# Kernel tuning notes

Hardware: AMD Instinct MI355X
Metric: run time of the kernel (lower is better)

Reference implementation:

```python
import jax
import jax.numpy as jnp
from jax import lax

D_MODEL = 2048
BATCH = 4
SEQ = 2048
DEPTH = 4

GRID_W = 64
CTX_LEN = 256
N_MIXERS = 3
EXPAND = 2
D_INNER = EXPAND * D_MODEL
HEAD_DIM = 128
N_HEADS = D_INNER // HEAD_DIM
WIN_H = 8
WIN_W = 16
RPB_H = 2 * WIN_H - 1
RPB_W = 2 * WIN_W - 1
POOL_SIZES = (2, 4, 8, 16)
N_POOL_GROUPS = len(POOL_SIZES)
POOL_GROUP = D_INNER // N_POOL_GROUPS
HGRN_HEADS = D_INNER // HEAD_DIM
HGRN_KDIM = 128
FORGET_DIM = HGRN_HEADS * HGRN_KDIM
CHUNK = 32
N_NA = (DEPTH + 2) // 3
N_POOL = (DEPTH + 1) // 3
N_HGRN = DEPTH // 3
EPS = 1e-6
MOD_STD = 0.5


def rmsnorm(x, g):
    xf = x.astype(jnp.float32)
    y = xf * lax.rsqrt(jnp.mean(xf * xf, axis=-1, keepdims=True) + EPS)
    return (y * g.astype(jnp.float32)).astype(x.dtype)


def _heads(t):
    b, n, _ = t.shape
    return t.reshape(b, n, -1, HEAD_DIM).transpose(0, 2, 1, 3)


def na_mixer(h, hc, w_in, rpb, w_out, need_ctx):
    B, T, _ = h.shape
    rows = T // GRID_W
    wh = min(WIN_H, rows)
    q, k, v, z = jnp.split(h @ w_in, 4, axis=-1)
    qc, kc, vc, zc = jnp.split(hc @ w_in, 4, axis=-1)
    sc = HEAD_DIM ** -0.5
    grid = (B, N_HEADS, rows, GRID_W, HEAD_DIM)
    qg = (_heads(q) * sc).reshape(grid)
    kg = _heads(k).reshape(grid)
    vg = _heads(v).reshape(grid)
    kch, vch = _heads(kc), _heads(vc)
    col = jnp.arange(GRID_W)
    c0 = jnp.clip(col - WIN_W // 2, 0, GRID_W - WIN_W)
    dcol = col[None, :] - col[:, None]
    col_in = (col[None, :] >= c0[:, None]) & (col[None, :] < c0[:, None] + WIN_W)
    rpb_c = rpb[:, :, jnp.clip(dcol, -(WIN_W - 1), WIN_W - 1) + (WIN_W - 1)]
    n_lat = wh * GRID_W

    def row_block(args):
        r, q_r = args
        r0 = jnp.clip(r - wh // 2, 0, rows - wh)
        k_b = lax.dynamic_slice_in_dim(kg, r0, wh, axis=2)
        v_b = lax.dynamic_slice_in_dim(vg, r0, wh, axis=2)
        drow = r0 + jnp.arange(wh) - r + (WIN_H - 1)
        bias = jnp.take(rpb_c, drow, axis=1).transpose(0, 2, 1, 3)
        s_lat = jnp.einsum('bhqd,bhrkd->bhqrk', q_r, k_b).astype(jnp.float32) + bias.astype(jnp.float32)
        s_lat = jnp.where(col_in[:, None, :], s_lat, -jnp.inf).reshape(B, N_HEADS, GRID_W, n_lat)
        s_ctx = jnp.einsum('bhqd,bhmd->bhqm', q_r, kch).astype(jnp.float32)
        p = jax.nn.softmax(jnp.concatenate([s_lat, s_ctx], axis=-1), axis=-1).astype(v_b.dtype)
        p_lat = p[..., :n_lat].reshape(B, N_HEADS, GRID_W, wh, GRID_W)
        return (jnp.einsum('bhqrk,bhrkd->bhqd', p_lat, v_b)
                + jnp.einsum('bhqm,bhmd->bhqd', p[..., n_lat:], vch))

    o = lax.map(row_block, (jnp.arange(rows), qg.transpose(2, 0, 1, 3, 4)))
    o = o.transpose(1, 0, 3, 2, 4).reshape(B, T, D_INNER)
    y = (o * jax.nn.silu(z)) @ w_out
    yc = None
    if need_ctx:
        qch = _heads(qc) * sc
        pc = jax.nn.softmax(jnp.einsum('bhqd,bhkd->bhqk', qch, kch).astype(jnp.float32), axis=-1)
        oc = jnp.einsum('bhqk,bhkd->bhqd', pc.astype(vch.dtype), vch)
        oc = oc.transpose(0, 2, 1, 3).reshape(B, -1, D_INNER)
        yc = (oc * jax.nn.silu(zc)) @ w_out
    return y, yc


def centred_mean(u, w):
    T = u.shape[1]
    cs = jnp.cumsum(u.astype(jnp.float32), axis=1)
    cs = jnp.pad(cs, ((0, 0), (1, 0), (0, 0)))
    t = jnp.arange(T)
    lo = jnp.clip(t - w // 2, 0, T)
    hi = jnp.clip(t + w - w // 2, 0, T)
    cnt = (hi - lo).astype(jnp.float32)
    return ((cs[:, hi] - cs[:, lo]) / cnt[None, :, None]).astype(u.dtype)


def _pool_branch(t, w_in, w_grp, scale, w_out):
    u, z = jnp.split(t @ w_in, 2, axis=-1)
    ug = u.reshape(u.shape[0], u.shape[1], N_POOL_GROUPS, POOL_GROUP)
    pooled = jnp.stack([centred_mean(ug[:, :, g, :], POOL_SIZES[g]) for g in range(N_POOL_GROUPS)], axis=2) - ug
    y = jnp.einsum('btgc,gce->btge', pooled, w_grp).reshape(u.shape) * scale
    return (y * jax.nn.silu(z)) @ w_out


def pool_mixer(h, hc, w_in, w_grp, scale, w_out, need_ctx):
    y = _pool_branch(h, w_in, w_grp, scale, w_out)
    yc = _pool_branch(hc, w_in, w_grp, scale, w_out) if need_ctx else None
    return y, yc


def hgrn_scan(q, k, v, logf, s0):
    B, H, N, _ = q.shape
    dv = v.shape[-1]
    nc = N // CHUNK

    def chunks(t):
        return t.astype(jnp.float32).reshape(B, H, nc, CHUNK, t.shape[-1]).transpose(2, 0, 1, 3, 4)

    lower = jnp.tril(jnp.ones((CHUNK, CHUNK), dtype=bool))[:, :, None]

    def step(S, inp):
        qc, kc, vc, lf = inp
        b = jnp.cumsum(lf, axis=2)
        diff = b[:, :, :, None, :] - b[:, :, None, :, :]
        decay = jnp.exp(jnp.where(lower, diff, -jnp.inf))
        att = jnp.einsum('bhtsk,bhsk->bhts', qc[:, :, :, None, :] * decay, kc)
        o = jnp.einsum('bhts,bhsv->bhtv', att, vc) + jnp.einsum('bhtk,bhkv->bhtv', qc * jnp.exp(b), S)
        b_end = b[:, :, -1:, :]
        S = (jnp.exp(b_end[:, :, 0, :])[..., None] * S
             + jnp.einsum('bhsk,bhsv->bhkv', kc * jnp.exp(b_end - b), vc))
        return S, o

    S, o = lax.scan(step, s0, (chunks(q), chunks(k), chunks(v), chunks(logf)))
    return o.transpose(1, 2, 0, 3, 4).reshape(B, H, N, dv), S


def _hgrn_project(t, w_in, lb):
    Bn, N, _ = t.shape
    F = FORGET_DIM
    q, a_f, a_b, v, z = jnp.split(t @ w_in, [F, 2 * F, 3 * F, 3 * F + D_INNER], axis=-1)

    def hd(a, d):
        return a.reshape(Bn, N, HGRN_HEADS, d).transpose(0, 2, 1, 3)

    f_f = lb[0] + (1.0 - lb[0]) * jax.nn.sigmoid(a_f.astype(jnp.float32))
    f_b = lb[1] + (1.0 - lb[1]) * jax.nn.sigmoid(a_b.astype(jnp.float32))
    return (hd(jax.nn.silu(q), HGRN_KDIM), hd(1.0 - f_f, HGRN_KDIM), hd(jnp.log(f_f), HGRN_KDIM),
            hd(1.0 - f_b, HGRN_KDIM), hd(jnp.log(f_b), HGRN_KDIM), hd(v, HEAD_DIM), z)


def _hgrn_out(o, z, g, w_out):
    B, H, N, dv = o.shape
    o = o.transpose(0, 2, 1, 3)
    o = o * lax.rsqrt(jnp.mean(o * o, axis=-1, keepdims=True) + EPS)
    o = (o.reshape(B, N, H * dv) * g.astype(jnp.float32)).astype(z.dtype)
    return (o * jax.nn.silu(z)) @ w_out


def hgrn_mixer(h, hc, layer, w_in, lb_raw, g_norm, w_out, need_ctx):
    probs = jax.nn.softmax(lb_raw.astype(jnp.float32), axis=1)
    lb = (jnp.cumsum(probs, axis=1) - probs[:, :1])[:, layer]
    q, kf, lff, kb, lfb, v, z = _hgrn_project(h, w_in, lb)
    qc, kfc, lffc, kbc, lfbc, vc, zc = _hgrn_project(hc, w_in, lb)
    s0 = jnp.zeros((h.shape[0], HGRN_HEADS, HGRN_KDIM, HEAD_DIM), jnp.float32)

    def flip(t):
        return jnp.flip(t, axis=2)

    oc_f, s_f = hgrn_scan(qc, kfc, vc, lffc, s0)
    oc_b, s_b = hgrn_scan(flip(qc), flip(kbc), flip(vc), flip(lfbc), s0)
    o_f, _ = hgrn_scan(q, kf, v, lff, s_f)
    o_b, _ = hgrn_scan(flip(q), flip(kb), flip(v), flip(lfb), s_b)
    y = _hgrn_out(o_f + flip(o_b), z, g_norm, w_out)
    yc = _hgrn_out(oc_f + flip(oc_b), zc, g_norm, w_out) if need_ctx else None
    return y, yc


def setup_inputs(seed: int = 0) -> dict:
    key = jax.random.key(seed)
    ks = jax.random.split(key, 20)
    f32 = jnp.float32

    def nrm(k, shape, s):
        return jax.random.normal(k, shape, f32) * s

    return {
        'x': nrm(ks[0], (BATCH, SEQ, D_MODEL), 1.0),
        'c': nrm(ks[1], (BATCH, D_MODEL), 1.0),
        'ctx': nrm(ks[2], (BATCH, CTX_LEN, D_MODEL), 1.0),
        'c_ctx': nrm(ks[3], (D_MODEL,), 1.0),
        'w_mod': nrm(ks[4], (DEPTH, D_MODEL, 3 * D_MODEL), MOD_STD * D_MODEL ** -0.5),
        'b_mod': nrm(ks[5], (DEPTH, 3 * D_MODEL), 0.02),
        'g_pre': 1.0 + nrm(ks[6], (DEPTH, D_MODEL), 0.02),
        'g_post': 1.0 + nrm(ks[7], (DEPTH, D_MODEL), 0.02),
        'na_w_in': nrm(ks[8], (N_NA, D_MODEL, 4 * D_INNER), D_MODEL ** -0.5),
        'na_rpb': nrm(ks[9], (N_NA, N_HEADS, RPB_H, RPB_W), 0.1),
        'na_w_out': nrm(ks[10], (N_NA, D_INNER, D_MODEL), D_INNER ** -0.5),
        'pool_w_in': nrm(ks[11], (N_POOL, D_MODEL, 2 * D_INNER), D_MODEL ** -0.5),
        'pool_w_grp': nrm(ks[12], (N_POOL, N_POOL_GROUPS, POOL_GROUP, POOL_GROUP), POOL_GROUP ** -0.5),
        'pool_scale': 1.0 + nrm(ks[13], (N_POOL, D_INNER), 0.02),
        'pool_w_out': nrm(ks[14], (N_POOL, D_INNER, D_MODEL), D_INNER ** -0.5),
        'hgrn_w_in': nrm(ks[15], (N_HGRN, D_MODEL, 3 * FORGET_DIM + 2 * D_INNER), D_MODEL ** -0.5),
        'hgrn_lb': nrm(ks[16], (2, DEPTH, FORGET_DIM), 0.1),
        'hgrn_gnorm': 1.0 + nrm(ks[17], (N_HGRN, D_INNER), 0.02),
        'hgrn_w_out': nrm(ks[18], (N_HGRN, D_INNER, D_MODEL), D_INNER ** -0.5),
    }


def reference(x, c, ctx, c_ctx, w_mod, b_mod, g_pre, g_post, na_w_in, na_rpb, na_w_out,
              pool_w_in, pool_w_grp, pool_scale, pool_w_out, hgrn_w_in, hgrn_lb, hgrn_gnorm, hgrn_w_out):
    xc = ctx
    for i in range(DEPTH):
        kind, j = i % N_MIXERS, i // N_MIXERS
        need_ctx = i < DEPTH - 1
        mod = jax.nn.silu(c) @ w_mod[i] + b_mod[i]
        shift, scale, gate = jnp.split(mod[:, None, :], 3, axis=-1)
        modc = jax.nn.silu(c_ctx) @ w_mod[i] + b_mod[i]
        shift_c, scale_c, gate_c = jnp.split(modc, 3, axis=-1)
        h = rmsnorm(x, g_pre[i]) * (1.0 + scale) + shift
        hc = rmsnorm(xc, g_pre[i]) * (1.0 + scale_c) + shift_c
        if kind == 0:
            y, yc = na_mixer(h, hc, na_w_in[j], na_rpb[j], na_w_out[j], need_ctx)
        elif kind == 1:
            y, yc = pool_mixer(h, hc, pool_w_in[j], pool_w_grp[j], pool_scale[j], pool_w_out[j], need_ctx)
        else:
            y, yc = hgrn_mixer(h, hc, i, hgrn_w_in[j], hgrn_lb, hgrn_gnorm[j], hgrn_w_out[j], need_ctx)
        x = x + gate * rmsnorm(y, g_post[i])
        if need_ctx:
            xc = xc + gate_c * rmsnorm(yc, g_post[i])
    return x
```

## Files before the change

kernel.hip:

```cpp
#ifndef DBG_NL
#define DBG_NL 4
#endif
#include <hip/hip_runtime.h>
#include <hip/hip_cooperative_groups.h>
#include <cstdio>
#include <cstdint>
namespace cg = cooperative_groups;

#define LAS __attribute__((address_space(3)))
typedef unsigned short bf16_t;
typedef short bf16x8 __attribute__((ext_vector_type(8)));
typedef float f32x4 __attribute__((ext_vector_type(4)));
typedef unsigned u32x4 __attribute__((ext_vector_type(4)));
typedef unsigned u32x2 __attribute__((ext_vector_type(2)));

constexpr int DM = 2048, NB = 4, SEQ = 2048, CTX = 256, DI = 4096;
constexpr int MLAT = NB * SEQ, MCTX = NB * CTX, MTOT = MLAT + MCTX;
constexpr float EPS = 1e-6f;
constexpr int NTHR = 512, NWAVES = 8;
constexpr int LDS_BYTES = 147456;

constexpr size_t MiB = 1u << 20;
constexpr size_t WS_MOD = 1 * MiB;
constexpr size_t WS_LB = WS_MOD + 512 * 1024;
constexpr size_t WS_XC = 2 * MiB;
constexpr size_t WS_H = 10 * MiB;
constexpr size_t WS_WIN = 46 * MiB;
constexpr size_t WS_WOUT = 126 * MiB;
constexpr size_t WS_WG = 142 * MiB;
constexpr size_t WS_S0 = 150 * MiB;
constexpr size_t SLOT = 72 * MiB;
constexpr size_t WS_END = WS_S0 + 9 * SLOT;

typedef __bf16 bf2_t __attribute__((ext_vector_type(2)));
__device__ __forceinline__ unsigned pk2(float lo, float hi) { bf2_t v; v.x = (__bf16)lo; v.y = (__bf16)hi; return __builtin_bit_cast(unsigned, v); }
__device__ __forceinline__ float bflo(unsigned w) { return __uint_as_float(w << 16); }
__device__ __forceinline__ float bfhi(unsigned w) { return __uint_as_float(w & 0xffff0000u); }
__device__ __forceinline__ float fast_exp(float x) { return __expf(x); }
__device__ __forceinline__ float silu_f(float x) { return x * __builtin_amdgcn_rcpf(1.0f + __expf(-x)); }
__device__ __forceinline__ float wave_sum(float v) {
#pragma unroll
    for (int o = 1; o < 64; o <<= 1) v += __shfl_xor(v, o);
    return v;
}
#define LDS_WAIT() asm volatile("s_waitcnt lgkmcnt(0)" ::: "memory")
#define LAUNDER_V(x) asm volatile("" : "+v"(x))
#define LAUNDER_S(x) asm volatile("" : "+s"(x))
__device__ __forceinline__ int my_tid() { int t = threadIdx.x; LAUNDER_V(t); return t; }

namespace pg8 {
constexpr int BM = 256, BK = 64, HALF = 128, HTB = HALF * BK * 2, STAGE_BYTES = 8 * HTB, NXCD = 8, WGM = 8;
__device__ __forceinline__ int lds_byte(int r, int c) { const int st = (r >> 4) * 2 + (c >> 5), rr = r & 15, cc = c & 31, ob = rr * 64 + cc * 2; return st * 1024 + (ob ^ (((ob >> 9) & 1) << 5)); }
__device__ __forceinline__ void stage_rc(int b, int& R, int& C) { const int st = b / 1024, sb = b % 1024, swz = sb ^ (((sb >> 9) & 1) << 5); R = (st >> 1) * 16 + swz / 64; C = (st & 1) * 32 + (swz % 64) / 2; }
__device__ __forceinline__ int perm32(int rho) { const int n = rho >> 4, i = rho & 15; return 8 * (i >> 2) + 4 * n + (i & 3); }

struct Job {
    const bf16_t* A; const bf16_t* Bt; int nM, nN; int agdiv; size_t agstride;
    int segw; int acts; void* o0; void* o1; void* o2; void* o3; int ldo;
    const float* aux_f; const bf16_t* aux_b;
    int nt, ksplit, kofs, ostride;
};
__device__ __forceinline__ void job_write(LAS unsigned char* p, const Job& J) {
    *(LAS unsigned long long*)(p + 0) = (unsigned long long)J.A; *(LAS unsigned long long*)(p + 8) = (unsigned long long)J.Bt;
    *(LAS int*)(p + 16) = J.nM; *(LAS int*)(p + 20) = J.nN; *(LAS int*)(p + 24) = J.agdiv; *(LAS int*)(p + 28) = J.ldo;
    *(LAS unsigned long long*)(p + 32) = (unsigned long long)J.agstride; *(LAS int*)(p + 40) = J.segw; *(LAS int*)(p + 44) = J.acts;
    *(LAS unsigned long long*)(p + 48) = (unsigned long long)J.o0; *(LAS unsigned long long*)(p + 56) = (unsigned long long)J.o1;
    *(LAS unsigned long long*)(p + 64) = (unsigned long long)J.o2; *(LAS unsigned long long*)(p + 72) = (unsigned long long)J.o3;
    *(LAS unsigned long long*)(p + 80) = (unsigned long long)J.aux_f; *(LAS unsigned long long*)(p + 88) = (unsigned long long)J.aux_b;
    *(LAS int*)(p + 108) = J.nt; *(LAS int*)(p + 112) = J.ksplit; *(LAS int*)(p + 116) = J.kofs; *(LAS int*)(p + 120) = J.ostride;
}
__device__ __forceinline__ int jl_i(const LAS unsigned char* p) { return __builtin_amdgcn_readfirstlane(*(const LAS int*)p); }
__device__ __forceinline__ unsigned long long jl_p(const LAS unsigned char* p) {
    const unsigned lo = (unsigned)__builtin_amdgcn_readfirstlane(*(const LAS int*)p), hi = (unsigned)__builtin_amdgcn_readfirstlane(*(const LAS int*)(p + 4));
    return ((unsigned long long)hi << 32) | lo;
}
struct Unit { int job, pm, pn, ks, nt; };

__device__ __forceinline__ void decode_tile(int l, int nM, int nN, int& pm, int& pn) {
    const int nwg = nM * nN; int wgid = l;
    { const int q = nwg / NXCD, r = nwg % NXCD, xcd = wgid % NXCD, off = wgid / NXCD; wgid = (xcd < r ? xcd * (q + 1) : r * (q + 1) + (xcd - r) * q) + off; }
    const int nig = WGM * nN, gid = wgid / nig, fm = gid * WGM, gsz = (nM - fm) < WGM ? (nM - fm) : WGM;
    pm = fm + ((wgid % nig) % gsz); pn = (wgid % nig) / gsz;
}

__device__ __forceinline__ void store_bf8(bf16_t* p, const f32x4& v0, const f32x4& v1) {
    u32x4 w; w.x = pk2(v0[0], v0[1]); w.y = pk2(v0[2], v0[3]); w.z = pk2(v1[0], v1[1]); w.w = pk2(v1[2], v1[3]);
    *(u32x4*)p = w;
}

__device__ __forceinline__ void epilogue(const f32x4 (&acc)[2][2][4][2], const LAS unsigned char* jt, const Unit& u, int wr, int wc, int fr_, int fq_) {
    int fr = fr_, fq = fq_; asm volatile("" : "+v"(fr), "+v"(fq));
    const LAS unsigned char* jp = jt + u.job * 128;
    const int segw = jl_i(jp + 40), acts = jl_i(jp + 44);
    const int colt = u.pn * BM; const int seg = colt / segw; const int act = (acts >> (4 * seg)) & 15;
    void* op = (void*)jl_p(jp + 48 + 8 * seg);
    const int col0 = colt - seg * segw + wc * 32 + 8 * fq;
    const int row0 = u.pm * BM + wr * 64 + fr;
    const int ldo = jl_i(jp + 28);
    const float* aux_f = (const float*)jl_p(jp + 80); const bf16_t* aux_b = (const bf16_t*)jl_p(jp + 88);
    if (act <= 2) {
        bf16_t* O = (bf16_t*)op + (size_t)u.ks * jl_i(jp + 120);
#pragma unroll
        for (int ai = 0; ai < 2; ++ai)
#pragma unroll
            for (int m = 0; m < 4; ++m) {
                bf16_t* rowp = O + (size_t)(row0 + ai * HALF + m * 16) * ldo + col0;
#pragma unroll
                for (int bj = 0; bj < 2; ++bj) {
                    f32x4 v0 = acc[ai][bj][m][0], v1 = acc[ai][bj][m][1];
                    if (act == 1) { v0 *= 0.08838834764831845f; v1 *= 0.08838834764831845f; }
                    if (act == 2) {
#pragma unroll
                        for (int j = 0; j < 4; ++j) { v0[j] = silu_f(v0[j]); v1[j] = silu_f(v1[j]); }
                    }
                    store_bf8(rowp + bj * HALF, v0, v1);
                }
            }
    } else if (act == 7) {
        bf16_t* O = (bf16_t*)op;
#pragma unroll
        for (int ai = 0; ai < 2; ++ai)
#pragma unroll
            for (int m = 0; m < 4; ++m) {
                const int token = row0 + ai * HALF + m * 16;
#pragma unroll
                for (int bj = 0; bj < 2; ++bj) {
                    const int col = col0 + bj * HALF, hd = col >> 7, d0 = col & 127;
                    store_bf8(O + ((size_t)(token >> 3) * 32 + hd) * 1024 + (d0 >> 4) * 128 + (token & 7) * 16 + ((d0 >> 3) & 1) * 8, acc[ai][bj][m][0], acc[ai][bj][m][1]);
                }
            }
    } else if (act == 8) {
        bf16_t* O = (bf16_t*)op;
#pragma unroll
        for (int ai = 0; ai < 2; ++ai)
#pragma unroll
            for (int m = 0; m < 4; ++m) {
                const int rr = row0 + ai * HALF + m * 16;
#pragma unroll
                for (int bj = 0; bj < 2; ++bj) {
                    const int t0 = col0 + bj * HALF;
                    store_bf8(O + ((size_t)(t0 >> 3) * 32 + (rr >> 7)) * 1024 + (rr & 127) * 8, acc[ai][bj][m][0], acc[ai][bj][m][1]);
                }
            }
    } else if (act == 3 || act == 4) {
        float* O = (float*)op;
        const float* lbp = aux_f + (act - 3) * 4096 + col0;
#pragma unroll
        for (int bj = 0; bj < 2; ++bj) {
            const f32x4 l0 = *(const f32x4*)(lbp + bj * HALF), l1 = *(const f32x4*)(lbp + bj * HALF + 4);
#pragma unroll
            for (int ai = 0; ai < 2; ++ai)
#pragma unroll
                for (int m = 0; m < 4; ++m) {
                    float* rowp = O + (size_t)(row0 + ai * HALF + m * 16) * ldo + col0 + bj * HALF;
                    f32x4 v0 = acc[ai][bj][m][0], v1 = acc[ai][bj][m][1];
#pragma unroll
                    for (int j = 0; j < 4; ++j) {
                        const float s0 = __builtin_amdgcn_rcpf(1.0f + __expf(-v0[j])), s1 = __builtin_amdgcn_rcpf(1.0f + __expf(-v1[j]));
                        v0[j] = __logf(l0[j] + (1.0f - l0[j]) * s0); v1[j] = __logf(l1[j] + (1.0f - l1[j]) * s1);
                    }
                    *(f32x4*)rowp = v0; *(f32x4*)(rowp + 4) = v1;
                }
        }
    } else if (act == 5) {
        float* O = (float*)op;
#pragma unroll
        for (int ai = 0; ai < 2; ++ai)
#pragma unroll
            for (int m = 0; m < 4; ++m) {
                float* rowp = O + (size_t)(row0 + ai * HALF + m * 16) * ldo + col0;
#pragma unroll
                for (int bj = 0; bj < 2; ++bj) { *(f32x4*)(rowp + bj * HALF) = acc[ai][bj][m][0]; *(f32x4*)(rowp + bj * HALF + 4) = acc[ai][bj][m][1]; }
            }
    } else {
        bf16_t* O = (bf16_t*)op;
#pragma unroll
        for (int bj = 0; bj < 2; ++bj) {
            const f32x4 s0 = *(const f32x4*)(aux_f + col0 + bj * HALF), s1 = *(const f32x4*)(aux_f + col0 + bj * HALF + 4);
#pragma unroll
            for (int ai = 0; ai < 2; ++ai)
#pragma unroll
                for (int m = 0; m < 4; ++m) {
                    const size_t off = (size_t)(row0 + ai * HALF + m * 16) * ldo + col0 + bj * HALF;
                    const u32x4 z = *(const u32x4*)(aux_b + off);
                    f32x4 v0 = acc[ai][bj][m][0] * s0, v1 = acc[ai][bj][m][1] * s1;
                    v0[0] *= bflo(z.x); v0[1] *= bfhi(z.x); v0[2] *= bflo(z.y); v0[3] *= bfhi(z.y);
                    v1[0] *= bflo(z.z); v1[1] *= bfhi(z.z); v1[2] *= bflo(z.w); v1[3] *= bfhi(z.w);
                    store_bf8(O + off, v0, v1);
                }
        }
    }
}

__device__ __forceinline__ bool next_unit(int i, int G, int c, const LAS unsigned char* jt, int n0, int n1, Unit& u) {
    const int L = i * G + c; if (L >= n0 + n1) return false;
    const int job = L < n0 ? 0 : 1; const LAS unsigned char* jp = jt + job * 128;
    const int l = job ? L - n0 : L, ksplit = jl_i(jp + 112);
    u.job = job; u.ks = l % ksplit; u.nt = jl_i(jp + 108); decode_tile(l / ksplit, jl_i(jp + 16), jl_i(jp + 20), u.pm, u.pn);
    return true;
}
__device__ __forceinline__ const char* unit_a(const LAS unsigned char* jt, const Unit& u, size_t tstep) {
    const LAS unsigned char* jp = jt + u.job * 128;
    return (const char*)jl_p(jp + 0) + (size_t)(u.pn / jl_i(jp + 24)) * jl_p(jp + 32) * 2 + (size_t)u.pm * tstep + (size_t)(u.ks * jl_i(jp + 116));
}
__device__ __forceinline__ const char* unit_b(const LAS unsigned char* jt, const Unit& u, size_t tstep) {
    const LAS unsigned char* jp = jt + u.job * 128;
    return (const char*)jl_p(jp + 8) + (size_t)u.pn * tstep + (size_t)(u.ks * jl_i(jp + 116));
}

__device__ __forceinline__ void gemm_phase(LAS unsigned char* lds, const LAS unsigned char* jt, const int K  , const int n0, const int n1, const int G, const int c) {
    int tid_ = threadIdx.x; asm volatile("" : "+v"(tid_));
    const int tid = tid_, wid = __builtin_amdgcn_readfirstlane(tid >> 6), lane = tid & 63, wr = wid >> 2, wc = wid & 3, fr = lane & 15, fq = lane >> 4;
    unsigned voffA[2], voffB[2];
#pragma unroll
    for (int i = 0; i < 2; ++i) { int R, C; stage_rc(tid * 16 + i * 8192, R, C); const int Rb = (R & ~31) + perm32(R & 31);
        voffA[i] = (unsigned)(R * K + C) * 2u; voffB[i] = (unsigned)(Rb * K + C) * 2u; }
    const size_t kstep = (size_t)(BK * 2);
    const size_t hstep = (size_t)HALF * K * 2;
    const size_t tstep = 2 * hstep;
    const unsigned ldsw = (unsigned)wid * 1024u;
    const int aoff = lds_byte(wr * 64 + fr, fq * 8), boff = lds_byte(wc * 32 + fr, fq * 8);
#define PG8_SA(b, h) (((b) * 2 + (h)) * HTB)
#define PG8_SB(b, h) ((4 + (b) * 2 + (h)) * HTB)
#define PG8_STAGE(bufoff, gbase, voff) do { _Pragma("unroll") for (int _i = 0; _i < 2; ++_i) \
        __builtin_amdgcn_global_load_lds((const unsigned*)((const char*)(gbase) + (voff)[_i]), (LAS unsigned*)(lds + (bufoff) + ldsw + _i * 8192), 16, 0, 0); } while (0)
#define PG8_LDA(dst, b, h) do { _Pragma("unroll") for (int m = 0; m < 4; ++m) _Pragma("unroll") for (int k = 0; k < 2; ++k) dst[m][k] = *(const LAS bf16x8*)(lds + PG8_SA(b, h) + aoff + m * 2048 + k * 1024); } while (0)
#define PG8_LDB(dst, b, h) do { _Pragma("unroll") for (int n = 0; n < 2; ++n) _Pragma("unroll") for (int k = 0; k < 2; ++k) dst[n][k] = *(const LAS bf16x8*)(lds + PG8_SB(b, h) + boff + n * 2048 + k * 1024); } while (0)
#define PG8_MMA(ai, bj, At, Bt) do { __builtin_amdgcn_s_setprio(1); _Pragma("unroll") for (int m = 0; m < 4; ++m) _Pragma("unroll") for (int n = 0; n < 2; ++n) _Pragma("unroll") for (int k = 0; k < 2; ++k) \
        acc[ai][bj][m][n] = __builtin_amdgcn_mfma_f32_16x16x32_bf16(Bt[n][k], At[m][k], acc[ai][bj][m][n], 0, 0, 0); __builtin_amdgcn_s_setprio(0); } while (0)
#define PG8_WAIT_V(n) asm volatile("s_waitcnt vmcnt(" #n ")" ::: "memory")
#define PG8_WAIT_L(n) asm volatile("s_waitcnt lgkmcnt(" #n ")" ::: "memory")
#define PG8_BAR __builtin_amdgcn_s_barrier()
#define PG8_SCHED __builtin_amdgcn_sched_barrier(0)
#define PG8_UA(u) unit_a(jt, (u), tstep)
#define PG8_UB(u) unit_b(jt, (u), tstep)
    Unit cur, nxt; int ui = 0;
    if (!next_unit(0, G, c, jt, n0, n1, cur)) return;
    f32x4 acc[2][2][4][2];
#pragma unroll
    for (int a = 0; a < 2; ++a)
#pragma unroll
        for (int b = 0; b < 2; ++b)
#pragma unroll
            for (int m = 0; m < 4; ++m)
#pragma unroll
                for (int n = 0; n < 2; ++n) acc[a][b][m][n] = (f32x4){0.f, 0.f, 0.f, 0.f};
    bf16x8 At[4][2], B0[2][2], B1[2][2];
    const char* cA = PG8_UA(cur); const char* cB = PG8_UB(cur);
    PG8_STAGE(PG8_SB(0, 0), cB, voffB); PG8_STAGE(PG8_SB(0, 1), cB + hstep, voffB); PG8_STAGE(PG8_SA(0, 0), cA, voffA); PG8_STAGE(PG8_SA(0, 1), cA + hstep, voffA);
    if (wr == 1) PG8_BAR;
    PG8_WAIT_V(2); PG8_BAR;
    PG8_STAGE(PG8_SB(1, 0), cB + kstep, voffB); PG8_STAGE(PG8_SA(1, 0), cA + kstep, voffA); PG8_STAGE(PG8_SB(1, 1), cB + hstep + kstep, voffB);
    PG8_WAIT_V(6); PG8_BAR;
    for (;;) {
        const bool has_next = next_unit(ui + 1, G, c, jt, n0, n1, nxt);
        const char* nA = cA; const char* nB = cB;
        if (has_next) { nA = PG8_UA(nxt); nB = PG8_UB(nxt); }
        const int nt = cur.nt;
        for (int t = 0; t < nt; t += 2) {
            const bool last = (t == nt - 2);
            const char* a1 = cA + (size_t)(t + 1) * kstep;
            const char* a2 = last ? nA : cA + (size_t)(t + 2) * kstep; const char* b2 = last ? nB : cB + (size_t)(t + 2) * kstep;
            const char* a3 = a2 + kstep; const char* b3 = b2 + kstep;
            PG8_LDB(B0, 0, 0); PG8_LDB(B1, 0, 1); PG8_SCHED; PG8_LDA(At, 0, 0); PG8_STAGE(PG8_SA(1, 1), a1 + hstep, voffA);
            PG8_WAIT_V(8); PG8_WAIT_L(0); PG8_BAR; PG8_MMA(0, 0, At, B0); PG8_MMA(0, 1, At, B1); PG8_BAR; PG8_SCHED;
            PG8_LDA(At, 0, 1); PG8_STAGE(PG8_SB(0, 0), b2, voffB); PG8_STAGE(PG8_SB(0, 1), b2 + hstep, voffB); PG8_STAGE(PG8_SA(0, 0), a2, voffA);
            PG8_WAIT_V(8); PG8_WAIT_L(0); PG8_BAR; PG8_MMA(1, 0, At, B0); PG8_MMA(1, 1, At, B1); PG8_BAR; PG8_SCHED;
            PG8_LDB(B0, 1, 0); PG8_LDB(B1, 1, 1); PG8_SCHED; PG8_LDA(At, 1, 0); PG8_STAGE(PG8_SA(0, 1), a2 + hstep, voffA);
            PG8_WAIT_V(8); PG8_WAIT_L(0); PG8_BAR; PG8_MMA(0, 0, At, B0); PG8_MMA(0, 1, At, B1); PG8_BAR; PG8_SCHED;
            PG8_LDA(At, 1, 1); PG8_STAGE(PG8_SB(1, 0), b3, voffB); PG8_STAGE(PG8_SB(1, 1), b3 + hstep, voffB); PG8_STAGE(PG8_SA(1, 0), a3, voffA);
            PG8_WAIT_V(8); PG8_WAIT_L(0); PG8_BAR; PG8_MMA(1, 0, At, B0); PG8_MMA(1, 1, At, B1); PG8_BAR; PG8_SCHED;
        }
        if (wr == 0) PG8_BAR;
        epilogue(acc, jt, cur, wr, wc, fr, fq);
        if (!has_next) break;
#pragma unroll
        for (int a = 0; a < 2; ++a)
#pragma unroll
            for (int b = 0; b < 2; ++b)
#pragma unroll
                for (int m = 0; m < 4; ++m)
#pragma unroll
                    for (int n = 0; n < 2; ++n) acc[a][b][m][n] = (f32x4){0.f, 0.f, 0.f, 0.f};
        cur = nxt; cA = nA; cB = nB; ++ui;
        if (wr == 1) PG8_BAR;
    }
    PG8_WAIT_V(0);
    PG8_BAR;
#undef PG8_SA
#undef PG8_SB
#undef PG8_STAGE
// ... 55 lines not shown
        for (int it = gw; it < n_in + n_out; it += NGW) {
            if (it < n_in) tr_item(win, DM, 20480, WIN, 0x34210, scr, it, lane);
            else tr_item(wout, DI, DM, WOUT, 0x43210, scr, it - n_in, lane);
        }
    }
}

__device__ __forceinline__ void row_phase(const Args& a, int li, int gw, int NGW, int lane) {
    const float* MOD = (const float*)(a.ws + WS_MOD);
    float* XC = (float*)(a.ws + WS_XC); bf16_t* H = (bf16_t*)(a.ws + WS_H);
    const bf16_t* Y = (const bf16_t*)(a.ws + WS_S0 + 5 * SLOT);
    const int nrows = (li == 4) ? MLAT : MTOT;
    for (int row = gw; row < nrows; row += NGW) {
        const bool lat = row < MLAT;
        const int mr = lat ? (row >> 11) : 4;
        float* xrow = lat ? a.out + (size_t)row * DM : XC + (size_t)(row - MLAT) * DM;
        f32x4 xv[8];
        if (li == 0) {
            const float* src = lat ? a.in[0] + (size_t)row * DM : a.in[2] + (size_t)(row - MLAT) * DM;
#pragma unroll
            for (int j = 0; j < 8; ++j) xv[j] = *(const f32x4*)(src + 4 * lane + 256 * j);
#pragma unroll
            for (int j = 0; j < 8; ++j) *(f32x4*)(xrow + 4 * lane + 256 * j) = xv[j];
        } else {
            const bool upd = !(li == 4 && !lat);
#pragma unroll
            for (int j = 0; j < 8; ++j) xv[j] = *(const f32x4*)(xrow + 4 * lane + 256 * j);
            if (upd) {
                const bf16_t* yrow = Y + (size_t)row * DM;
                const float* gate = MOD + (size_t)((li - 1) * 5 + mr) * 6144 + 4096;
                const float* gpost = a.in[7] + (size_t)(li - 1) * DM;
                f32x4 yv[8]; float ss = 0.f;
#pragma unroll
                for (int j = 0; j < 8; ++j) {
                    if (lat) { const u32x2 yw = *(const u32x2*)(yrow + 4 * lane + 256 * j); yv[j] = (f32x4){bflo(yw.x), bfhi(yw.x), bflo(yw.y), bfhi(yw.y)}; }
                    else {
                        const bf16_t* pr = (const bf16_t*)(a.ws + WS_S0 + 7 * SLOT) + (size_t)(row - MLAT) * DM + 4 * lane + 256 * j;
                        yv[j] = (f32x4){0.f, 0.f, 0.f, 0.f};
#pragma unroll
                        for (int ks = 0; ks < 8; ++ks) { const u32x2 yw = *(const u32x2*)(pr + (size_t)ks * MCTX * DM); yv[j] += (f32x4){bflo(yw.x), bfhi(yw.x), bflo(yw.y), bfhi(yw.y)}; }
                    }
                    ss += (yv[j].x * yv[j].x + yv[j].y * yv[j].y) + (yv[j].z * yv[j].z + yv[j].w * yv[j].w); }
                const float rstd = rsqrtf(wave_sum(ss) * (1.0f / DM) + EPS);
#pragma unroll
                for (int j = 0; j < 8; ++j) {
                    const f32x4 g = *(const f32x4*)(gate + 4 * lane + 256 * j), gp = *(const f32x4*)(gpost + 4 * lane + 256 * j);
                    xv[j] += g * (yv[j] * rstd * gp);
                    *(f32x4*)(xrow + 4 * lane + 256 * j) = xv[j];
                }
            }
        }
        if (li < 4) {
            float ss = 0.f;
#pragma unroll
            for (int j = 0; j < 8; ++j) ss += (xv[j].x * xv[j].x + xv[j].y * xv[j].y) + (xv[j].z * xv[j].z + xv[j].w * xv[j].w);
            const float rstd = rsqrtf(wave_sum(ss) * (1.0f / DM) + EPS);
            const float* shift = MOD + (size_t)(li * 5 + mr) * 6144; const float* scale = shift + 2048;
            const float* gpre = a.in[6] + (size_t)li * DM;
            bf16_t* hrow = H + (size_t)row * DM;
#pragma unroll
            for (int j = 0; j < 8; ++j) {
                const f32x4 sh = *(const f32x4*)(shift + 4 * lane + 256 * j), sc = *(const f32x4*)(scale + 4 * lane + 256 * j), gp = *(const f32x4*)(gpre + 4 * lane + 256 * j);
                const f32x4 hv = (xv[j] * rstd * gp) * (1.0f + sc) + sh;
                u32x2 w; w.x = pk2(hv.x, hv.y); w.y = pk2(hv.z, hv.w);
                *(u32x2*)(hrow + 4 * lane + 256 * j) = w;
            }
        }
    }
}

__device__ __forceinline__ void init_phase(const Args& a, LAS unsigned char* lds, int G) {
    LAS float* sc = (LAS float*)lds;
    LAS float* red = sc + 5 * 2048;
    const int tid = my_tid();
    float* MOD = (float*)(a.ws + WS_MOD); float* LB = (float*)(a.ws + WS_LB);
// ... 343 lines not shown
            if (og + 1u == (tg + 1u) * nx) xb_add(&bar[XB_TOPGEN], 1u);
            else XB_SPIN(xb_ld(&bar[XB_TOPGEN]) == tg, bar);
            __builtin_amdgcn_fence(__ATOMIC_ACQUIRE, "agent");
            xb_add(&bar[XB_XGEN(b.x)], 1u);
            asm volatile("s_waitcnt vmcnt(0)" ::: "memory");
        } else {
            XB_SPIN(xb_ld(&bar[XB_XGEN(b.x)]) == gen, bar);
            __builtin_amdgcn_fence(__ATOMIC_ACQUIRE, "agent");
            asm volatile("s_waitcnt vmcnt(0)" ::: "memory");
        }
    }
    __syncthreads();
}


enum { OP_INIT = 0, OP_ROW = 1, OP_G1 = 2, OP_ATT = 3, OP_POOL = 4, OP_GG = 5, OP_SCAN = 6, OP_GATE = 7, OP_G2 = 8, OP_FINAL = 9 };
constexpr int NPHASE = 20;
constexpr int JOB_OFF = LDS_BYTES - 4096;
constexpr int BAR_ST_OFF = LDS_BYTES - 16;

__global__ void __launch_bounds__(NTHR, 2) fwd_mega(Args a0) {
    extern __shared__ __attribute__((aligned(16))) unsigned char lds_raw[];
    LAS unsigned char* lds = (LAS unsigned char*)lds_raw;
    cg::grid_group grid = cg::this_grid();
    const int G = gridDim.x, bid = blockIdx.x;
    if (a0.ws == nullptr) grid.sync();
    if (threadIdx.x == 0) {
        unsigned char* ws = a0.ws;
        bf16_t* H = (bf16_t*)(ws + WS_H); bf16_t* WIN = (bf16_t*)(ws + WS_WIN); bf16_t* WOUT = (bf16_t*)(ws + WS_WOUT); bf16_t* WG = (bf16_t*)(ws + WS_WG);
        const float* LB = (const float*)(ws + WS_LB);
        const int BIG = 1 << 30;
#define SLW(i) (ws + WS_S0 + (size_t)(i) * SLOT)
#define JW(gi, J0, J1, K, n0, n1) do { LAS unsigned char* p_ = lds + JOB_OFF + (gi) * 256; pg8::job_write(p_, J0); pg8::job_write(p_ + 128, J1); *(LAS int*)(p_ + 96) = (K); *(LAS int*)(p_ + 100) = (n0); *(LAS int*)(p_ + 104) = (n1); } while (0)
        const pg8::Job na0{H, WIN, 36, 48, BIG, 0, 4096, 0x271, SLW(0), SLW(1), SLW(2), nullptr, DI, nullptr, nullptr, 32, 1, 0, 0};
        const pg8::Job na1{WIN + (size_t)12288 * DM, H, 16, 36, BIG, 0, BIG, 0x8, SLW(3), nullptr, nullptr, nullptr, MTOT, nullptr, nullptr, 32, 1, 0, 0};
        const pg8::Job g2a{(const bf16_t*)SLW(4), WOUT, 32, 8, BIG, 0, BIG, 0x0, SLW(5), nullptr, nullptr, nullptr, DM, nullptr, nullptr, 64, 1, 0, 0};
        const pg8::Job g2c{(const bf16_t*)SLW(0), WOUT, 32, 8, BIG, 0, BIG, 0x0, SLW(5), nullptr, nullptr, nullptr, DM, nullptr, nullptr, 64, 1, 0, 0};
        const pg8::Job g2l{(const bf16_t*)SLW(4), WOUT, 32, 8, BIG, 0, BIG, 0x0, SLW(5), nullptr, nullptr, nullptr, DM, nullptr, nullptr, 64, 1, 0, 0};
        const pg8::Job g2xa{(const bf16_t*)SLW(4) + (size_t)MLAT * DI, WOUT, 4, 8, BIG, 0, BIG, 0x0, SLW(7), nullptr, nullptr, nullptr, DM, nullptr, nullptr, 8, 8, 1024, MCTX * DM};
        const pg8::Job g2xc{(const bf16_t*)SLW(0) + (size_t)MLAT * DI, WOUT, 4, 8, BIG, 0, BIG, 0x0, SLW(7), nullptr, nullptr, nullptr, DM, nullptr, nullptr, 8, 8, 1024, MCTX * DM};
        const pg8::Job p0{H, WIN, 36, 32, BIG, 0, 4096, 0x20, SLW(0), SLW(2), nullptr, nullptr, DI, nullptr, nullptr, 32, 1, 0, 0};
        const pg8::Job pg{(const bf16_t*)SLW(1), WG, 36, 16, 4, (size_t)MTOT * 1024, BIG, 0x6, SLW(4), nullptr, nullptr, nullptr, DI, a0.in[13], (const bf16_t*)SLW(2), 16, 1, 0, 0};
        const pg8::Job h0{H, WIN, 36, 64, BIG, 0, 4096, 0x2432, SLW(0), SLW(5), SLW(7), SLW(2), DI, LB, nullptr, 32, 1, 0, 0};
        const pg8::Job h1{WIN + (size_t)16384 * DM, H, 16, 36, BIG, 0, BIG, 0x0, SLW(3), nullptr, nullptr, nullptr, MTOT, nullptr, nullptr, 32, 1, 0, 0};
        JW(0, na0, na1, DM, 36 * 48, 16 * 36); JW(1, g2a, g2xa, DI, 32 * 8, 256);
        JW(2, p0, p0, DM, 36 * 32, 0); JW(3, pg, pg, 1024, 36 * 16, 0); JW(4, g2a, g2xa, DI, 32 * 8, 256);
        JW(5, h0, h1, DM, 36 * 64, 16 * 36); JW(6, g2c, g2xc, DI, 32 * 8, 256);
        JW(7, na0, na1, DM, 36 * 48, 16 * 36); JW(8, g2l, g2l, DI, 32 * 8, 0);
#undef JW
#undef SLW
    }
    {
        volatile LAS unsigned* st0 = (volatile LAS unsigned*)(lds + BAR_ST_OFF);
        if (threadIdx.x < 2) st0[threadIdx.x] = 0u;
        __syncthreads();
    }
    const XcdBarrier xbar = xcd_barrier_post((unsigned*)a0.ws, (volatile LAS unsigned*)(lds + BAR_ST_OFF));
#define SL(i) (ws + WS_S0 + (size_t)(i) * SLOT)
    const int BIG = 1 << 30;

    for (int ph = 0; ph < NPHASE; ++ph) {
        int li, op;
        if (ph == 0) { li = 0; op = OP_INIT; }
        else if (ph < 5) { li = 0; const int k = ph - 1; op = k == 0 ? OP_ROW : (k == 1 ? OP_G1 : (k == 2 ? OP_ATT : OP_G2)); }
        else if (ph < 10) { li = 1; const int k = ph - 5; op = k == 0 ? OP_ROW : (k == 1 ? OP_G1 : (k == 2 ? OP_POOL : (k == 3 ? OP_GG : OP_G2))); }
        else if (ph < 15) { li = 2; const int k = ph - 10; op = k == 0 ? OP_ROW : (k == 1 ? OP_G1 : (k == 2 ? OP_SCAN : (k == 3 ? OP_GATE : OP_G2))); }
        else if (ph < 19) { li = 3; const int k = ph - 15; op = k == 0 ? OP_ROW : (k == 1 ? OP_G1 : (k == 2 ? OP_ATT : OP_G2)); }
        else { li = 4; op = OP_FINAL; }
        const int kind = li % 3; const bool need_ctx = li < 3;
#if DBG_NL < 4
        if (li > DBG_NL || (li == DBG_NL && op != OP_ROW)) continue;
#endif
        Args a = a0;
#pragma unroll
        for (int i = 0; i < 19; ++i) LAUNDER_S(a.in[i]);
        LAUNDER_S(a.out); LAUNDER_S(a.ws);
        unsigned char* ws = a.ws;
        int tid_ = threadIdx.x; asm volatile("" : "+v"(tid_));
        const int tid = tid_, wave = __builtin_amdgcn_readfirstlane(tid >> 6), lane = tid & 63;
        const int gw = bid * NWAVES + wave, NGW = G * NWAVES;
        int gK = 0, gn0 = 0, gn1 = 0; const LAS unsigned char* jt = lds + JOB_OFF;
        if (op == OP_INIT) {
#ifdef ZERO_WS
            {
                u32x4* p = (u32x4*)(ws + WS_MOD); const size_t n16 = (WS_END - WS_MOD) / 16;
                for (size_t i = (size_t)bid * NTHR + tid; i < n16; i += (size_t)G * NTHR) p[i] = (u32x4){0u, 0u, 0u, 0u};
            }
#endif
#ifndef NO_MISC
            init_phase(a, lds, G);
            __syncthreads();
            transpose_layer(a, 0, lds, gw, NGW, wave, lane);
#ifdef PROBE_TR
            transpose_layer(a, 0, lds, gw, NGW, wave, lane);
#endif
#endif
        } else if (op == OP_ROW || op == OP_FINAL) {
#ifndef NO_MISC
            row_phase(a, li, gw, NGW, lane);
            if (li > 0 && li < 4) transpose_layer(a, li, lds, gw, NGW, wave, lane);
#ifdef PROBE_TR
            if (li > 0 && li < 4) transpose_layer(a, li, lds, gw, NGW, wave, lane);
#endif
#endif
        } else if (op == OP_ATT) {
#ifndef NO_ATTN
            attn_phase(a, li, lds, G, need_ctx ? 1 : 0);
#ifdef PROBE_ATT
            attn_phase(a, li, lds, G, need_ctx ? 1 : 0);
// ... 55 lines not shown
```

Before: 4.221 ms.

## Drop split-K for context out-projection, merge ctx rows into main GEMM job

Removes the split-K path (ksplit/kofs/ostride per unit) and instead treats the context rows as extra M tiles of the out-projection GEMM (nM 32→36), so context outputs are written directly and the row phase no longer sums eight partial slices. Epilogue pointers are marked as global address space so the compiler can emit global rather than flat memory instructions, and pointer laundering is done through an opaque zero offset instead of per-pointer asm. This trades split-K parallelism for the small context GEMM against one fewer reduction pass and simpler unit decoding; load balance across workgroups changes since the context tiles now run a full K loop.

```diff
diff --git a/kernel.hip b/kernel.hip
--- a/kernel.hip
+++ b/kernel.hip
@@ -8,6 +8,7 @@
 namespace cg = cooperative_groups;
 
 #define LAS __attribute__((address_space(3)))
+#define GAS __attribute__((address_space(1)))
 typedef unsigned short bf16_t;
 typedef short bf16x8 __attribute__((ext_vector_type(8)));
 typedef float f32x4 __attribute__((ext_vector_type(4)));
@@ -58,7 +59,6 @@
     const bf16_t* A; const bf16_t* Bt; int nM, nN; int agdiv; size_t agstride;
     int segw; int acts; void* o0; void* o1; void* o2; void* o3; int ldo;
     const float* aux_f; const bf16_t* aux_b;
-    int nt, ksplit, kofs, ostride;
 };
 __device__ __forceinline__ void job_write(LAS unsigned char* p, const Job& J) {
     *(LAS unsigned long long*)(p + 0) = (unsigned long long)J.A; *(LAS unsigned long long*)(p + 8) = (unsigned long long)J.Bt;
@@ -67,14 +67,13 @@
     *(LAS unsigned long long*)(p + 48) = (unsigned long long)J.o0; *(LAS unsigned long long*)(p + 56) = (unsigned long long)J.o1;
     *(LAS unsigned long long*)(p + 64) = (unsigned long long)J.o2; *(LAS unsigned long long*)(p + 72) = (unsigned long long)J.o3;
     *(LAS unsigned long long*)(p + 80) = (unsigned long long)J.aux_f; *(LAS unsigned long long*)(p + 88) = (unsigned long long)J.aux_b;
-    *(LAS int*)(p + 108) = J.nt; *(LAS int*)(p + 112) = J.ksplit; *(LAS int*)(p + 116) = J.kofs; *(LAS int*)(p + 120) = J.ostride;
 }
 __device__ __forceinline__ int jl_i(const LAS unsigned char* p) { return __builtin_amdgcn_readfirstlane(*(const LAS int*)p); }
 __device__ __forceinline__ unsigned long long jl_p(const LAS unsigned char* p) {
     const unsigned lo = (unsigned)__builtin_amdgcn_readfirstlane(*(const LAS int*)p), hi = (unsigned)__builtin_amdgcn_readfirstlane(*(const LAS int*)(p + 4));
     return ((unsigned long long)hi << 32) | lo;
 }
-struct Unit { int job, pm, pn, ks, nt; };
+struct Unit { int job, pm, pn; };
 
 __device__ __forceinline__ void decode_tile(int l, int nM, int nN, int& pm, int& pn) {
     const int nwg = nM * nN; int wgid = l;
@@ -83,9 +82,9 @@
     pm = fm + ((wgid % nig) % gsz); pn = (wgid % nig) / gsz;
 }
 
-__device__ __forceinline__ void store_bf8(bf16_t* p, const f32x4& v0, const f32x4& v1) {
+__device__ __forceinline__ void store_bf8(GAS bf16_t* p, const f32x4& v0, const f32x4& v1) {
     u32x4 w; w.x = pk2(v0[0], v0[1]); w.y = pk2(v0[2], v0[3]); w.z = pk2(v1[0], v1[1]); w.w = pk2(v1[2], v1[3]);
-    *(u32x4*)p = w;
+    *(GAS u32x4*)p = w;
 }
 
 __device__ __forceinline__ void epilogue(const f32x4 (&acc)[2][2][4][2], const LAS unsigned char* jt, const Unit& u, int wr, int wc, int fr_, int fq_) {
@@ -93,18 +92,18 @@
     const LAS unsigned char* jp = jt + u.job * 128;
     const int segw = jl_i(jp + 40), acts = jl_i(jp + 44);
     const int colt = u.pn * BM; const int seg = colt / segw; const int act = (acts >> (4 * seg)) & 15;
-    void* op = (void*)jl_p(jp + 48 + 8 * seg);
+    GAS unsigned char* op = (GAS unsigned char*)jl_p(jp + 48 + 8 * seg);
     const int col0 = colt - seg * segw + wc * 32 + 8 * fq;
     const int row0 = u.pm * BM + wr * 64 + fr;
     const int ldo = jl_i(jp + 28);
-    const float* aux_f = (const float*)jl_p(jp + 80); const bf16_t* aux_b = (const bf16_t*)jl_p(jp + 88);
+    const GAS float* aux_f = (const GAS float*)jl_p(jp + 80); const GAS bf16_t* aux_b = (const GAS bf16_t*)jl_p(jp + 88);
     if (act <= 2) {
-        bf16_t* O = (bf16_t*)op + (size_t)u.ks * jl_i(jp + 120);
+        GAS bf16_t* O = (GAS bf16_t*)op;
 #pragma unroll
         for (int ai = 0; ai < 2; ++ai)
 #pragma unroll
             for (int m = 0; m < 4; ++m) {
-                bf16_t* rowp = O + (size_t)(row0 + ai * HALF + m * 16) * ldo + col0;
+                GAS bf16_t* rowp = O + (size_t)(row0 + ai * HALF + m * 16) * ldo + col0;
 #pragma unroll
                 for (int bj = 0; bj < 2; ++bj) {
                     f32x4 v0 = acc[ai][bj][m][0], v1 = acc[ai][bj][m][1];
@@ -117,7 +116,7 @@
                 }
             }
     } else if (act == 7) {
-        bf16_t* O = (bf16_t*)op;
+        GAS bf16_t* O = (GAS bf16_t*)op;
 #pragma unroll
         for (int ai = 0; ai < 2; ++ai)
 #pragma unroll
@@ -130,7 +129,7 @@
                 }
             }
     } else if (act == 8) {
-        bf16_t* O = (bf16_t*)op;
+        GAS bf16_t* O = (GAS bf16_t*)op;
 #pragma unroll
         for (int ai = 0; ai < 2; ++ai)
 #pragma unroll
@@ -143,46 +142,46 @@
                 }
             }
     } else if (act == 3 || act == 4) {
-        float* O = (float*)op;
-        const float* lbp = aux_f + (act - 3) * 4096 + col0;
+        GAS float* O = (GAS float*)op;
+        const GAS float* lbp = aux_f + (act - 3) * 4096 + col0;
 #pragma unroll
         for (int bj = 0; bj < 2; ++bj) {
-            const f32x4 l0 = *(const f32x4*)(lbp + bj * HALF), l1 = *(const f32x4*)(lbp + bj * HALF + 4);
+            const f32x4 l0 = *(const GAS f32x4*)(lbp + bj * HALF), l1 = *(const GAS f32x4*)(lbp + bj * HALF + 4);
 #pragma unroll
             for (int ai = 0; ai < 2; ++ai)
 #pragma unroll
                 for (int m = 0; m < 4; ++m) {
-                    float* rowp = O + (size_t)(row0 + ai * HALF + m * 16) * ldo + col0 + bj * HALF;
+                    GAS float* rowp = O + (size_t)(row0 + ai * HALF + m * 16) * ldo + col0 + bj * HALF;
                     f32x4 v0 = acc[ai][bj][m][0], v1 = acc[ai][bj][m][1];
 #pragma unroll
                     for (int j = 0; j < 4; ++j) {
                         const float s0 = __builtin_amdgcn_rcpf(1.0f + __expf(-v0[j])), s1 = __builtin_amdgcn_rcpf(1.0f + __expf(-v1[j]));
                         v0[j] = __logf(l0[j] + (1.0f - l0[j]) * s0); v1[j] = __logf(l1[j] + (1.0f - l1[j]) * s1);
                     }
-                    *(f32x4*)rowp = v0; *(f32x4*)(rowp + 4) = v1;
+                    *(GAS f32x4*)rowp = v0; *(GAS f32x4*)(rowp + 4) = v1;
                 }
         }
     } else if (act == 5) {
-        float* O = (float*)op;
+        GAS float* O = (GAS float*)op;
 #pragma unroll
         for (int ai = 0; ai < 2; ++ai)
 #pragma unroll
             for (int m = 0; m < 4; ++m) {
-                float* rowp = O + (size_t)(row0 + ai * HALF + m * 16) * ldo + col0;
-#pragma unroll
-                for (int bj = 0; bj < 2; ++bj) { *(f32x4*)(rowp + bj * HALF) = acc[ai][bj][m][0]; *(f32x4*)(rowp + bj * HALF + 4) = acc[ai][bj][m][1]; }
+                GAS float* rowp = O + (size_t)(row0 + ai * HALF + m * 16) * ldo + col0;
+#pragma unroll
+                for (int bj = 0; bj < 2; ++bj) { *(GAS f32x4*)(rowp + bj * HALF) = acc[ai][bj][m][0]; *(GAS f32x4*)(rowp + bj * HALF + 4) = acc[ai][bj][m][1]; }
             }
     } else {
-        bf16_t* O = (bf16_t*)op;
+        GAS bf16_t* O = (GAS bf16_t*)op;
 #pragma unroll
         for (int bj = 0; bj < 2; ++bj) {
-            const f32x4 s0 = *(const f32x4*)(aux_f + col0 + bj * HALF), s1 = *(const f32x4*)(aux_f + col0 + bj * HALF + 4);
+            const f32x4 s0 = *(const GAS f32x4*)(aux_f + col0 + bj * HALF), s1 = *(const GAS f32x4*)(aux_f + col0 + bj * HALF + 4);
 #pragma unroll
             for (int ai = 0; ai < 2; ++ai)
 #pragma unroll
                 for (int m = 0; m < 4; ++m) {
                     const size_t off = (size_t)(row0 + ai * HALF + m * 16) * ldo + col0 + bj * HALF;
-                    const u32x4 z = *(const u32x4*)(aux_b + off);
+                    const u32x4 z = *(const GAS u32x4*)(aux_b + off);
                     f32x4 v0 = acc[ai][bj][m][0] * s0, v1 = acc[ai][bj][m][1] * s1;
                     v0[0] *= bflo(z.x); v0[1] *= bfhi(z.x); v0[2] *= bflo(z.y); v0[3] *= bfhi(z.y);
                     v1[0] *= bflo(z.z); v1[1] *= bfhi(z.z); v1[2] *= bflo(z.w); v1[3] *= bfhi(z.w);
@@ -195,22 +194,22 @@
 __device__ __forceinline__ bool next_unit(int i, int G, int c, const LAS unsigned char* jt, int n0, int n1, Unit& u) {
     const int L = i * G + c; if (L >= n0 + n1) return false;
     const int job = L < n0 ? 0 : 1; const LAS unsigned char* jp = jt + job * 128;
-    const int l = job ? L - n0 : L, ksplit = jl_i(jp + 112);
-    u.job = job; u.ks = l % ksplit; u.nt = jl_i(jp + 108); decode_tile(l / ksplit, jl_i(jp + 16), jl_i(jp + 20), u.pm, u.pn);
+    u.job = job; decode_tile(job ? L - n0 : L, jl_i(jp + 16), jl_i(jp + 20), u.pm, u.pn);
     return true;
 }
 __device__ __forceinline__ const char* unit_a(const LAS unsigned char* jt, const Unit& u, size_t tstep) {
     const LAS unsigned char* jp = jt + u.job * 128;
-    return (const char*)jl_p(jp + 0) + (size_t)(u.pn / jl_i(jp + 24)) * jl_p(jp + 32) * 2 + (size_t)u.pm * tstep + (size_t)(u.ks * jl_i(jp + 116));
+    return (const char*)jl_p(jp + 0) + (size_t)(u.pn / jl_i(jp + 24)) * jl_p(jp + 32) * 2 + (size_t)u.pm * tstep;
 }
 __device__ __forceinline__ const char* unit_b(const LAS unsigned char* jt, const Unit& u, size_t tstep) {
     const LAS unsigned char* jp = jt + u.job * 128;
-    return (const char*)jl_p(jp + 8) + (size_t)u.pn * tstep + (size_t)(u.ks * jl_i(jp + 116));
-}
-
-__device__ __forceinline__ void gemm_phase(LAS unsigned char* lds, const LAS unsigned char* jt, const int K  , const int n0, const int n1, const int G, const int c) {
+    return (const char*)jl_p(jp + 8) + (size_t)u.pn * tstep;
+}
+
+__device__ __forceinline__ void gemm_phase(LAS unsigned char* lds, const LAS unsigned char* jt, const int K, const int n0, const int n1, const int G, const int c) {
     int tid_ = threadIdx.x; asm volatile("" : "+v"(tid_));
     const int tid = tid_, wid = __builtin_amdgcn_readfirstlane(tid >> 6), lane = tid & 63, wr = wid >> 2, wc = wid & 3, fr = lane & 15, fq = lane >> 4;
+    const int nt = K / BK;
     unsigned voffA[2], voffB[2];
 #pragma unroll
     for (int i = 0; i < 2; ++i) { int R, C; stage_rc(tid * 16 + i * 8192, R, C); const int Rb = (R & ~31) + perm32(R & 31);
@@ -256,7 +255,6 @@
         const bool has_next = next_unit(ui + 1, G, c, jt, n0, n1, nxt);
         const char* nA = cA; const char* nB = cB;
         if (has_next) { nA = PG8_UA(nxt); nB = PG8_UB(nxt); }
-        const int nt = cur.nt;
         for (int t = 0; t < nt; t += 2) {
             const bool last = (t == nt - 2);
             const char* a1 = cA + (size_t)(t + 1) * kstep;
@@ -378,15 +376,7 @@
                 const float* gpost = a.in[7] + (size_t)(li - 1) * DM;
                 f32x4 yv[8]; float ss = 0.f;
 #pragma unroll
-                for (int j = 0; j < 8; ++j) {
-                    if (lat) { const u32x2 yw = *(const u32x2*)(yrow + 4 * lane + 256 * j); yv[j] = (f32x4){bflo(yw.x), bfhi(yw.x), bflo(yw.y), bfhi(yw.y)}; }
-                    else {
-                        const bf16_t* pr = (const bf16_t*)(a.ws + WS_S0 + 7 * SLOT) + (size_t)(row - MLAT) * DM + 4 * lane + 256 * j;
-                        yv[j] = (f32x4){0.f, 0.f, 0.f, 0.f};
-#pragma unroll
-                        for (int ks = 0; ks < 8; ++ks) { const u32x2 yw = *(const u32x2*)(pr + (size_t)ks * MCTX * DM); yv[j] += (f32x4){bflo(yw.x), bfhi(yw.x), bflo(yw.y), bfhi(yw.y)}; }
-                    }
-                    ss += (yv[j].x * yv[j].x + yv[j].y * yv[j].y) + (yv[j].z * yv[j].z + yv[j].w * yv[j].w); }
+                for (int j = 0; j < 8; ++j) { const u32x2 yw = *(const u32x2*)(yrow + 4 * lane + 256 * j); yv[j] = (f32x4){bflo(yw.x), bfhi(yw.x), bflo(yw.y), bfhi(yw.y)}; ss += (yv[j].x * yv[j].x + yv[j].y * yv[j].y) + (yv[j].z * yv[j].z + yv[j].w * yv[j].w); }
                 const float rstd = rsqrtf(wave_sum(ss) * (1.0f / DM) + EPS);
 #pragma unroll
                 for (int j = 0; j < 8; ++j) {
@@ -796,20 +786,18 @@
         const int BIG = 1 << 30;
 #define SLW(i) (ws + WS_S0 + (size_t)(i) * SLOT)
 #define JW(gi, J0, J1, K, n0, n1) do { LAS unsigned char* p_ = lds + JOB_OFF + (gi) * 256; pg8::job_write(p_, J0); pg8::job_write(p_ + 128, J1); *(LAS int*)(p_ + 96) = (K); *(LAS int*)(p_ + 100) = (n0); *(LAS int*)(p_ + 104) = (n1); } while (0)
-        const pg8::Job na0{H, WIN, 36, 48, BIG, 0, 4096, 0x271, SLW(0), SLW(1), SLW(2), nullptr, DI, nullptr, nullptr, 32, 1, 0, 0};
-        const pg8::Job na1{WIN + (size_t)12288 * DM, H, 16, 36, BIG, 0, BIG, 0x8, SLW(3), nullptr, nullptr, nullptr, MTOT, nullptr, nullptr, 32, 1, 0, 0};
-        const pg8::Job g2a{(const bf16_t*)SLW(4), WOUT, 32, 8, BIG, 0, BIG, 0x0, SLW(5), nullptr, nullptr, nullptr, DM, nullptr, nullptr, 64, 1, 0, 0};
-        const pg8::Job g2c{(const bf16_t*)SLW(0), WOUT, 32, 8, BIG, 0, BIG, 0x0, SLW(5), nullptr, nullptr, nullptr, DM, nullptr, nullptr, 64, 1, 0, 0};
-        const pg8::Job g2l{(const bf16_t*)SLW(4), WOUT, 32, 8, BIG, 0, BIG, 0x0, SLW(5), nullptr, nullptr, nullptr, DM, nullptr, nullptr, 64, 1, 0, 0};
-        const pg8::Job g2xa{(const bf16_t*)SLW(4) + (size_t)MLAT * DI, WOUT, 4, 8, BIG, 0, BIG, 0x0, SLW(7), nullptr, nullptr, nullptr, DM, nullptr, nullptr, 8, 8, 1024, MCTX * DM};
-        const pg8::Job g2xc{(const bf16_t*)SLW(0) + (size_t)MLAT * DI, WOUT, 4, 8, BIG, 0, BIG, 0x0, SLW(7), nullptr, nullptr, nullptr, DM, nullptr, nullptr, 8, 8, 1024, MCTX * DM};
-        const pg8::Job p0{H, WIN, 36, 32, BIG, 0, 4096, 0x20, SLW(0), SLW(2), nullptr, nullptr, DI, nullptr, nullptr, 32, 1, 0, 0};
-        const pg8::Job pg{(const bf16_t*)SLW(1), WG, 36, 16, 4, (size_t)MTOT * 1024, BIG, 0x6, SLW(4), nullptr, nullptr, nullptr, DI, a0.in[13], (const bf16_t*)SLW(2), 16, 1, 0, 0};
-        const pg8::Job h0{H, WIN, 36, 64, BIG, 0, 4096, 0x2432, SLW(0), SLW(5), SLW(7), SLW(2), DI, LB, nullptr, 32, 1, 0, 0};
-        const pg8::Job h1{WIN + (size_t)16384 * DM, H, 16, 36, BIG, 0, BIG, 0x0, SLW(3), nullptr, nullptr, nullptr, MTOT, nullptr, nullptr, 32, 1, 0, 0};
-        JW(0, na0, na1, DM, 36 * 48, 16 * 36); JW(1, g2a, g2xa, DI, 32 * 8, 256);
-        JW(2, p0, p0, DM, 36 * 32, 0); JW(3, pg, pg, 1024, 36 * 16, 0); JW(4, g2a, g2xa, DI, 32 * 8, 256);
-        JW(5, h0, h1, DM, 36 * 64, 16 * 36); JW(6, g2c, g2xc, DI, 32 * 8, 256);
+        const pg8::Job na0{H, WIN, 36, 48, BIG, 0, 4096, 0x271, SLW(0), SLW(1), SLW(2), nullptr, DI, nullptr, nullptr};
+        const pg8::Job na1{WIN + (size_t)12288 * DM, H, 16, 36, BIG, 0, BIG, 0x8, SLW(3), nullptr, nullptr, nullptr, MTOT, nullptr, nullptr};
+        const pg8::Job g2a{(const bf16_t*)SLW(4), WOUT, 36, 8, BIG, 0, BIG, 0x0, SLW(5), nullptr, nullptr, nullptr, DM, nullptr, nullptr};
+        const pg8::Job g2c{(const bf16_t*)SLW(0), WOUT, 36, 8, BIG, 0, BIG, 0x0, SLW(5), nullptr, nullptr, nullptr, DM, nullptr, nullptr};
+        const pg8::Job g2l{(const bf16_t*)SLW(4), WOUT, 32, 8, BIG, 0, BIG, 0x0, SLW(5), nullptr, nullptr, nullptr, DM, nullptr, nullptr};
+        const pg8::Job p0{H, WIN, 36, 32, BIG, 0, 4096, 0x20, SLW(0), SLW(2), nullptr, nullptr, DI, nullptr, nullptr};
+        const pg8::Job pg{(const bf16_t*)SLW(1), WG, 36, 16, 4, (size_t)MTOT * 1024, BIG, 0x6, SLW(4), nullptr, nullptr, nullptr, DI, a0.in[13], (const bf16_t*)SLW(2)};
+        const pg8::Job h0{H, WIN, 36, 64, BIG, 0, 4096, 0x2432, SLW(0), SLW(5), SLW(7), SLW(2), DI, LB, nullptr};
+        const pg8::Job h1{WIN + (size_t)16384 * DM, H, 16, 36, BIG, 0, BIG, 0x0, SLW(3), nullptr, nullptr, nullptr, MTOT, nullptr, nullptr};
+        JW(0, na0, na1, DM, 36 * 48, 16 * 36); JW(1, g2a, g2a, DI, 36 * 8, 0);
+        JW(2, p0, p0, DM, 36 * 32, 0); JW(3, pg, pg, 1024, 36 * 16, 0); JW(4, g2a, g2a, DI, 36 * 8, 0);
+        JW(5, h0, h1, DM, 36 * 64, 16 * 36); JW(6, g2c, g2c, DI, 36 * 8, 0);
         JW(7, na0, na1, DM, 36 * 48, 16 * 36); JW(8, g2l, g2l, DI, 32 * 8, 0);
 #undef JW
 #undef SLW
@@ -835,10 +823,11 @@
 #if DBG_NL < 4
         if (li > DBG_NL || (li == DBG_NL && op != OP_ROW)) continue;
 #endif
+        int zero_ = 0; LAUNDER_S(zero_);
         Args a = a0;
 #pragma unroll
-        for (int i = 0; i < 19; ++i) LAUNDER_S(a.in[i]);
-        LAUNDER_S(a.out); LAUNDER_S(a.ws);
+        for (int i = 0; i < 19; ++i) a.in[i] = a0.in[i] + zero_;
+        a.out = a0.out + zero_; a.ws = a0.ws + zero_;
         unsigned char* ws = a.ws;
         int tid_ = threadIdx.x; asm volatile("" : "+v"(tid_));
         const int tid = tid_, wave = __builtin_amdgcn_readfirstlane(tid >> 6), lane = tid & 63;
```

After: 4.067 ms. 3.7% less time.
